# Performance work log

Measured on AMD Instinct MI355X. Metric: run time of the kernel, lower is better.

The kernel has to match this reference:

```python
import jax
import jax.numpy as jnp
from jax import lax
import numpy as np

D_MODEL = 4096
BATCH = 2
SEQ = 4096
DEPTH = 2

MEM_LEN = 256
CONV_W = 4
RMS_EPS = 1e-6
W_A = D_MODEL // 2
NB_A = 8
BS_A = W_A // NB_A
LRU_C = 8.0
W_B = D_MODEL // 2
N_B = 64
H_B = W_B // N_B
R_W = 96
R_A = 96
RWKV_GN_EPS = 64e-5
B_SHIFT_W = 3 * W_B + R_W + R_A
W_C = D_MODEL // 2
H_C = 4
DV_C = W_C // H_C
DQK_C = DV_C // 2
QK_W = H_C * DQK_C
CHUNK = 64
MLSTM_GN_EPS = 1e-6
H_X = 4
DH_X = 128
W_X = H_X * DH_X
N_BRANCH = 4
IN_SIZES = (W_A, W_A, B_SHIFT_W, W_B, 2 * QK_W, W_C, W_C, W_C, 2 * H_C, W_X, W_X, N_BRANCH * D_MODEL)
C_IN = sum(IN_SIZES)


F32 = jnp.float32


def rmsnorm(x, g, eps=RMS_EPS):
    xf = x.astype(F32)
    y = xf * lax.rsqrt(jnp.mean(xf * xf, axis=-1, keepdims=True) + eps)
    return (y * g.astype(F32)).astype(x.dtype)


def head_layernorm(y, w, b, eps):
    mu = jnp.mean(y, axis=-1, keepdims=True)
    yc = y - mu
    var = jnp.mean(yc * yc, axis=-1, keepdims=True)
    out = (yc * lax.rsqrt(var + eps)).reshape(y.shape[0], y.shape[1], -1) * w.astype(F32)
    if b is not None:
        out = out + b.astype(F32)
    return out


def causal_dwconv(u, w, b):
    k_w = w.shape[0]
    s = u.shape[1]
    up = jnp.pad(u, ((0, 0), (k_w - 1, 0), (0, 0)))
    return sum(up[:, j:j + s] * w[j] for j in range(k_w)) + b


def token_shift(p, mu):
    prev = jnp.pad(p, ((0, 0), (1, 0), (0, 0)))[:, :-1]
    return p + (prev - p) * mu


def _lin_combine(left, right):
    a1, b1 = left
    a2, b2 = right
    return a1 * a2, a2 * b1 + b2


def rg_lru_branch(u_in, gate, conv_w, conv_b, w_a, b_a, w_x, b_x, lam):
    bsz, s, _ = u_in.shape
    u = causal_dwconv(u_in, conv_w, conv_b)
    ub = u.reshape(bsz, s, NB_A, BS_A)
    r = jax.nn.sigmoid(jnp.einsum('bsnc,ncd->bsnd', ub, w_a).reshape(bsz, s, W_A) + b_a)
    i = jax.nn.sigmoid(jnp.einsum('bsnc,ncd->bsnd', ub, w_x).reshape(bsz, s, W_A) + b_x)
    log_a = (-LRU_C * r.astype(F32) * jax.nn.softplus(-lam.astype(F32)))
    a = jnp.exp(log_a)
    mult = jnp.sqrt(-jnp.expm1(2.0 * log_a))
    bterm = mult * (i * u).astype(F32)
    _, h = lax.associative_scan(_lin_combine, (a, bterm), axis=1)
    return (h * jax.nn.silu(gate.astype(F32))).astype(u_in.dtype)


def rwkv7_branch(p, gate, mu, w0, w_up, a0, a_up, k_k, k_a, r_k, gn_w, gn_b):
    bsz, s, _ = p.shape
    q = token_shift(p, mu)
    r, k, v, wd, ad = jnp.split(q, [W_B, 2 * W_B, 3 * W_B, 3 * W_B + R_W], axis=-1)
    w_log = -jax.nn.softplus(-(w0 + jnp.tanh(wd) @ w_up)) - 0.5
    decay = jnp.exp(-jnp.exp(w_log.astype(F32)))
    a = jax.nn.sigmoid(a0 + ad @ a_up)

    def heads(t):
        return t.astype(F32).reshape(bsz, s, H_B, N_B)

    r, k, v, decay, a = heads(r), heads(k), heads(v), heads(decay), heads(a)
    kk = k * k_k.astype(F32).reshape(H_B, N_B)
    kk = kk / jnp.maximum(jnp.sqrt(jnp.sum(kk * kk, axis=-1, keepdims=True)), 1e-12)
    k = k * (1.0 + (a - 1.0) * k_a.astype(F32).reshape(H_B, N_B))
    kka = kk * a

    def step(state, inp):
        r_t, w_t, k_t, v_t, kk_t, kka_t = inp
        sa = jnp.einsum('bhij,bhj->bhi', state, kk_t)
        state = (state * w_t[:, :, None, :] - sa[..., None] * kka_t[:, :, None, :]
                 + v_t[..., None] * k_t[:, :, None, :])
        return state, jnp.einsum('bhij,bhj->bhi', state, r_t)

    xs = tuple(jnp.moveaxis(t, 1, 0) for t in (r, decay, k, v, kk, kka))
    state0 = jnp.zeros((bsz, H_B, N_B, N_B), F32)
    _, y = lax.scan(step, state0, xs)
    y = head_layernorm(jnp.moveaxis(y, 0, 1), gn_w, gn_b, RWKV_GN_EPS)
    bonus = (jnp.sum(r * k * r_k.astype(F32), axis=-1, keepdims=True) * v).reshape(bsz, s, W_B)
    return ((y + bonus) * jax.nn.silu(gate.astype(F32))).astype(p.dtype)


def mlstm_branch(qk_in, v_in, o_in, gate, if_in, conv_w, conv_b, b_i, b_f, gn_w):
    bsz, s, _ = v_in.shape
    n_chunks = s // CHUNK
    qk = jax.nn.silu(causal_dwconv(qk_in, conv_w, conv_b))
    q, k = jnp.split(qk, 2, axis=-1)
    q = q.reshape(bsz, s, H_C, DQK_C)
    k = k.reshape(bsz, s, H_C, DQK_C) * (DQK_C ** -0.5)
    v = v_in.reshape(bsz, s, H_C, DV_C)
    i_pre, f_pre = jnp.split(if_in, 2, axis=-1)
    log_i = (i_pre + b_i).astype(F32)
    log_f = jax.nn.log_sigmoid((f_pre + b_f).astype(F32))

    def to_chunks(t):
        t = t.astype(F32).reshape(bsz, n_chunks, CHUNK, H_C, *t.shape[3:])
        return jnp.moveaxis(t, (1, 3), (0, 2))

    causal = jnp.tril(jnp.ones((CHUNK, CHUNK), dtype=bool))

    def chunk_step(carry, inp):
        c_st, n_st, m_st = carry
        qc, kc, vc, li, lf = inp
        bcum = jnp.cumsum(lf, axis=-1)
        g_tot = bcum[..., -1]
        dmat = bcum[..., :, None] - bcum[..., None, :] + li[..., None, :]
        dmat = jnp.where(causal, dmat, -jnp.inf)
        inter = bcum + m_st[..., None]
        m_t = jnp.maximum(inter, jnp.max(dmat, axis=-1))
        w_intra = jnp.exp(dmat - m_t[..., None])
        w_inter = jnp.exp(inter - m_t)
        sc = jnp.einsum('bhld,bhsd->bhls', qc, kc) * w_intra
        num = (w_inter[..., None] * jnp.einsum('bhld,bhde->bhle', qc, c_st)
               + jnp.einsum('bhls,bhse->bhle', sc, vc))
        den = w_inter * jnp.einsum('bhld,bhd->bhl', qc, n_st) + jnp.sum(sc, axis=-1)
        h = num / jnp.maximum(jnp.abs(den), jnp.exp(-m_t))[..., None]
        le = g_tot[..., None] - bcum + li
        m_new = jnp.maximum(g_tot + m_st, jnp.max(le, axis=-1))
        keep = jnp.exp(g_tot + m_st - m_new)
        wk = jnp.exp(le - m_new[..., None])
        c_st = keep[..., None, None] * c_st + jnp.einsum('bhs,bhsd,bhse->bhde', wk, kc, vc)
        n_st = keep[..., None] * n_st + jnp.einsum('bhs,bhsd->bhd', wk, kc)
        return (c_st, n_st, m_new), h

    c0 = jnp.zeros((bsz, H_C, DQK_C, DV_C), F32)
    n0 = jnp.zeros((bsz, H_C, DQK_C), F32)
    m0 = jnp.full((bsz, H_C), -jnp.inf, F32)
    _, h = lax.scan(chunk_step, (c0, n0, m0), tuple(to_chunks(t) for t in (q, k, v, log_i, log_f)))
    h = jnp.moveaxis(h, (0, 2), (1, 3)).reshape(bsz, s, H_C, DV_C)
    o = jax.nn.sigmoid(o_in.astype(F32)).reshape(bsz, s, H_C, DV_C)
    hn = head_layernorm(h * o, gn_w, None, MLSTM_GN_EPS)
    return (hn * jax.nn.silu(gate.astype(F32))).astype(v_in.dtype)


def memory_xattn_branch(q_in, gate, mem_n, w_kv):
    bsz, s, _ = q_in.shape
    m_len = mem_n.shape[1]
    k, v = jnp.split(mem_n @ w_kv, 2, axis=-1)
    k = k.reshape(bsz, m_len, H_X, DH_X)
    v = v.reshape(bsz, m_len, H_X, DH_X)
    q = q_in.reshape(bsz, s, H_X, DH_X)
    logits = jnp.einsum('bshd,bmhd->bhsm', q, k).astype(F32) * (DH_X ** -0.5)
    probs = jax.nn.softmax(logits, axis=-1).astype(v.dtype)
    o = jnp.einsum('bhsm,bmhd->bshd', probs, v).reshape(bsz, s, W_X)
    return (o * jax.nn.silu(gate)).astype(q_in.dtype)


def hybrid_layer(x, mem, norm_g, mem_norm_g, w_in,
                 lru_conv_w, lru_conv_b, lru_wa, lru_ba, lru_wx, lru_bx, lru_lambda,
                 rwkv_mu, rwkv_w0, rwkv_w_up, rwkv_a0, rwkv_a_up, rwkv_k_k, rwkv_k_a, rwkv_r_k,
                 rwkv_gn_w, rwkv_gn_b,
                 mlstm_conv_w, mlstm_conv_b, mlstm_b_i, mlstm_b_f, mlstm_gn_w,
                 xattn_w_kv, w_branch_a, w_branch_b, w_branch_c, w_branch_x, w_out):
    bsz, s, d = x.shape
    h = rmsnorm(x, norm_g)
    proj = h @ w_in
    cuts = [int(c) for c in np.cumsum(IN_SIZES)[:-1]]
    (a_x, a_g, b_s, b_g, c_qk, c_v, c_o, c_g, c_if, x_q, x_g,
     gate_logits) = jnp.split(proj, cuts, axis=-1)
    y_a = rg_lru_branch(a_x, a_g, lru_conv_w, lru_conv_b, lru_wa, lru_ba, lru_wx, lru_bx, lru_lambda)
    y_b = rwkv7_branch(b_s, b_g, rwkv_mu, rwkv_w0, rwkv_w_up, rwkv_a0, rwkv_a_up,
                       rwkv_k_k, rwkv_k_a, rwkv_r_k, rwkv_gn_w, rwkv_gn_b)
    y_c = mlstm_branch(c_qk, c_v, c_o, c_g, c_if, mlstm_conv_w, mlstm_conv_b,
                       mlstm_b_i, mlstm_b_f, mlstm_gn_w)
    y_x = memory_xattn_branch(x_q, x_g, rmsnorm(mem, mem_norm_g), xattn_w_kv)
    gates = jax.nn.sigmoid(gate_logits.reshape(bsz, s, N_BRANCH, d))
    merged = (gates[:, :, 0] * (y_a @ w_branch_a) + gates[:, :, 1] * (y_b @ w_branch_b)
              + gates[:, :, 2] * (y_c @ w_branch_c) + gates[:, :, 3] * (y_x @ w_branch_x))
    return x + merged @ w_out


def setup_inputs(seed: int = 0) -> dict:
    key = jax.random.key(seed)
    ks = iter(jax.random.split(key, 40))
    L, D = DEPTH, D_MODEL

    def nrm(shape, scale):
        return scale * jax.random.normal(next(ks), shape, F32)

    def uni(shape, lo, hi):
        return jax.random.uniform(next(ks), shape, F32, lo, hi)

    u_lru = uni((L, W_A), 0.9, 0.999) ** (1.0 / LRU_C)
    lru_lambda = jnp.log(u_lru) - jnp.log1p(-u_lru)
    return {
        'x': nrm((BATCH, SEQ, D), 1.0),
        'mem': nrm((BATCH, MEM_LEN, D), 1.0),
        'norm_g': 1.0 + nrm((L, D), 0.01),
        'mem_norm_g': 1.0 + nrm((L, D), 0.01),
        'w_in': nrm((L, D, C_IN), D ** -0.5),
        'lru_conv_w': nrm((L, CONV_W, W_A), CONV_W ** -0.5),
        'lru_conv_b': nrm((L, W_A), 0.01),
        'lru_wa': nrm((L, NB_A, BS_A, BS_A), BS_A ** -0.5),
        'lru_ba': nrm((L, W_A), 0.01),
        'lru_wx': nrm((L, NB_A, BS_A, BS_A), BS_A ** -0.5),
        'lru_bx': nrm((L, W_A), 0.01),
        'lru_lambda': lru_lambda,
        'rwkv_mu': uni((L, B_SHIFT_W), 0.0, 1.0),
        'rwkv_w0': uni((L, W_B), -6.0, -1.0),
        'rwkv_w_up': nrm((L, R_W, W_B), 0.5 * R_W ** -0.5),
        'rwkv_a0': nrm((L, W_B), 0.1),
        'rwkv_a_up': nrm((L, R_A, W_B), R_A ** -0.5),
        'rwkv_k_k': 0.85 + nrm((L, W_B), 0.05),
        'rwkv_k_a': 1.0 + nrm((L, W_B), 0.05),
        'rwkv_r_k': nrm((L, H_B, N_B), 0.1),
        'rwkv_gn_w': 1.0 + nrm((L, W_B), 0.01),
        'rwkv_gn_b': nrm((L, W_B), 0.01),
        'mlstm_conv_w': nrm((L, CONV_W, 2 * QK_W), CONV_W ** -0.5),
        'mlstm_conv_b': nrm((L, 2 * QK_W), 0.01),
        'mlstm_b_i': nrm((L, H_C), 0.1),
        'mlstm_b_f': uni((L, H_C), 3.0, 6.0),
        'mlstm_gn_w': 1.0 + nrm((L, W_C), 0.01),
        'xattn_w_kv': nrm((L, D, 2 * W_X), D ** -0.5),
        'w_branch_a': nrm((L, W_A, D), W_A ** -0.5),
        'w_branch_b': nrm((L, W_B, D), W_B ** -0.5),
        'w_branch_c': nrm((L, W_C, D), W_C ** -0.5),
        'w_branch_x': nrm((L, W_X, D), W_X ** -0.5),
# ... rest of the reference not shown
```

## Files before the change

kernel.hip:

```cpp
#include <hip/hip_runtime.h>
#include <cstdio>
#include <cstdint>

#ifndef MK_PER_PHASE
#define MK_PER_PHASE 0
#endif

#define LAS __attribute__((address_space(3)))
#define GAS __attribute__((address_space(1)))
typedef unsigned short bf16;
typedef short bf16x8 __attribute__((ext_vector_type(8)));
typedef short s16x4 __attribute__((ext_vector_type(4)));
typedef float f32x4 __attribute__((ext_vector_type(4)));
typedef float f32x2 __attribute__((ext_vector_type(2)));
typedef unsigned u32x4 __attribute__((ext_vector_type(4)));
typedef unsigned u32x2 __attribute__((ext_vector_type(2)));
typedef int i32x4 __attribute__((ext_vector_type(4)));

constexpr int D = 4096, NBATCH = 2, SEQ = 4096, M = NBATCH * SEQ, DEPTH = 2, MEML = 256, MM = NBATCH * MEML;
constexpr int CIN = 38088;
constexpr int NPJ = 38400;
constexpr int PC_AX = 0, PC_AG = 2048, PC_BR = 4096, PC_BK = 6144, PC_BV = 8192, PC_BWD = 10240, PC_BAD = 10368, PC_BG = 10496,
              PC_CQK = 12544, PC_CV = 14592, PC_CG = 16640, PC_XQ = 18688, PC_XG = 19200, PC_IF = 19712, PC_CO = 19968, PC_GATE = 22016;
constexpr int PN_IF = PC_IF / 256;
// ... 376 lines not shown
        const char* base = (const char*)GL + ((size_t)(u.pm * 256 + wr * 64) * ldg + br * 4096 + u.pn * 256) * 2;
#pragma unroll
        for (int ai = 0; ai < 2; ++ai) { u32x4 g[16];
#pragma unroll
            for (int m = 0; m < 4; ++m) { const char* pm_ = base + (size_t)(ai * 128 + m * 16) * (ldg * 2); gl2_issue(g[4 * m], g[4 * m + 1], pm_, voff); gl2_issue(g[4 * m + 2], g[4 * m + 3], pm_ + 8192, voff); }
            GL_WAIT16(g);
#pragma unroll
            for (int m = 0; m < 4; ++m)
#pragma unroll
                for (int bj = 0; bj < 2; ++bj) { float f0[8], f1[8]; unpack8(g[4 * m + bj], f0); unpack8(g[4 * m + 2 + bj], f1);
#pragma unroll
                    for (int n = 0; n < 2; ++n)
#pragma unroll
                        for (int j = 0; j < 4; ++j) { const int q = 4 * n + j; acc[ai][bj][m][n][j] *= (1.0f + __expf(-f1[q])) * __builtin_amdgcn_rcpf(1.0f + __expf(-f0[q])); } } }
    }
    __device__ __forceinline__ void operator()(const f32x4 (&acc)[2][2][4][2], const pg8::Unit& u, int wr, int wc, int fr, int fq) const {
        const int row0 = u.pm * 256 + wr * 64 + fr, col0 = u.pn * 256 + wc * 32 + 8 * fq;
        const unsigned voff = (unsigned)(fr * (ldg * 2) + (wc * 32 + 8 * fq) * 2);
        const char* base = (const char*)GL + ((size_t)(u.pm * 256 + wr * 64) * ldg + 3 * 4096 + u.pn * 256) * 2;
#pragma unroll
        for (int ai = 0; ai < 2; ++ai) { u32x4 g[8];
#pragma unroll
            for (int m = 0; m < 4; ++m) gl2_issue(g[2 * m], g[2 * m + 1], base + (size_t)(ai * 128 + m * 16) * (ldg * 2), voff);
            GL_WAIT8(g);
#pragma unroll
            for (int m = 0; m < 4; ++m) { const int row = row0 + ai * 128 + m * 16;
#pragma unroll
                for (int bj = 0; bj < 2; ++bj) { float f[8]; unpack8(g[2 * m + bj], f);
                    const f32x4 v0 = acc[ai][bj][m][0], v1 = acc[ai][bj][m][1];
                    u32x4 w; w.x = cvt_pk_bf16(v0[0] * sigm(f[0]), v0[1] * sigm(f[1])); w.y = cvt_pk_bf16(v0[2] * sigm(f[2]), v0[3] * sigm(f[3]));
                    w.z = cvt_pk_bf16(v1[0] * sigm(f[4]), v1[1] * sigm(f[5])); w.w = cvt_pk_bf16(v1[2] * sigm(f[6]), v1[3] * sigm(f[7]));
                    *(u32x4*)(O + (size_t)row * 4096 + col0 + bj * 128) = w; } } }
    }
};
struct EpiOut {
    static constexpr bool PERM = false, HOOK = false;
    const float* XI; float* XO;
    __device__ __forceinline__ void operator()(const f32x4 (&acc)[2][2][4][2], const pg8::Unit& u, int wr, int wc, int fr, int fq) const {
        const int row0 = u.pm * 256 + wr * 64 + fr, col0 = u.pn * 256 + wc * 32 + 4 * fq;
        const unsigned voff = (unsigned)(fr * 16384 + (wc * 32 + 4 * fq) * 4);
        const char* base = (const char*)XI + ((size_t)(u.pm * 256 + wr * 64) * 4096 + u.pn * 256) * 4;
#pragma unroll
        for (int ai = 0; ai < 2; ++ai) { u32x4 g[16];
#pragma unroll
            for (int m = 0; m < 4; ++m) gl4f_issue(g[4 * m], g[4 * m + 1], g[4 * m + 2], g[4 * m + 3], base + (size_t)(ai * 128 + m * 16) * 16384, voff);
            GL_WAIT16(g);
#pragma unroll
            for (int m = 0; m < 4; ++m) { const size_t off = (size_t)(row0 + ai * 128 + m * 16) * 4096 + col0;
#pragma unroll
                for (int bj = 0; bj < 2; ++bj)
#pragma unroll
                    for (int n = 0; n < 2; ++n) { const f32x4 xi = __builtin_bit_cast(f32x4, g[4 * m + 2 * bj + n]); *(f32x4*)(XO + off + bj * 128 + n * 16) = xi + acc[ai][bj][m][n]; } } }
    }
};

struct Frame { LAS unsigned char* lds; int tid, lane, wave, bid, nblk; };
__device__ __forceinline__ Frame reframe(const Frame& G) { Frame F; F.lds = G.lds; F.wave = opaque_s(G.wave); F.lane = lane_id(); F.tid = F.wave * 64 + F.lane; F.bid = opaque_s(G.bid); F.nblk = opaque_s(G.nblk); return F; }

#define TR_PIN16(a, o) asm volatile("" : "+v"(a[o]), "+v"(a[o + 1]), "+v"(a[o + 2]), "+v"(a[o + 3]), "+v"(a[o + 4]), "+v"(a[o + 5]), "+v"(a[o + 6]), "+v"(a[o + 7]), "+v"(a[o + 8]), "+v"(a[o + 9]), "+v"(a[o + 10]), "+v"(a[o + 11]), "+v"(a[o + 12]), "+v"(a[o + 13]), "+v"(a[o + 14]), "+v"(a[o + 15]) :: "memory")
__device__ __forceinline__ void tr_load(float (&tv)[32], const float* W, size_t ldw, int k0, int n0, int lane) {
#pragma unroll
    for (int i = 0; i < 32; ++i) tv[i] = W[(size_t)(k0 + 2 * i + (lane >> 5)) * ldw + n0 + (lane & 31)];
}
__device__ __forceinline__ void tr_item(const float (&tv)[32], bf16* WT, size_t ldt, LAS float* scr, int k0, int n0, int lane) {
#pragma unroll
    for (int i = 0; i < 32; ++i) scr[(2 * i + (lane >> 5)) * 33 + (lane & 31)] = tv[i];
    LDS_WAIT(); asm volatile("" ::: "memory");
    const int c = lane & 7;
#pragma unroll
    for (int j = 0; j < 4; ++j) { const int n = (lane >> 3) + 8 * j; const LAS float* s = scr + (8 * c) * 33 + n;
        u32x4 o; o.x = pk2(s[0 * 33], s[1 * 33]); o.y = pk2(s[2 * 33], s[3 * 33]); o.z = pk2(s[4 * 33], s[5 * 33]); o.w = pk2(s[6 * 33], s[7 * 33]);
        *(u32x4*)(WT + (size_t)(n0 + n) * ldt + k0 + 8 * c) = o; }
    LDS_WAIT(); asm volatile("" ::: "memory");
}
__device__ __forceinline__ void tr_job(const Frame& F, const float* W, size_t ldw, int K, int ncols, bf16* WT, size_t ldt) {
    LAS float* scr = (LAS float*)(F.lds + F.wave * 16384);
    const int gw = F.bid * NWAVES + F.wave, NGW = F.nblk * NWAVES, nb = ncols / 32, items = (K / 64) * nb;
    for (int it = gw; it < items; it += 2 * NGW) { float tv[32], tn[32]; const int nx = it + NGW, nc = nx < items ? nx : it;
        tr_load(tv, W, ldw, 64 * (it / nb), 32 * (it % nb), F.lane); tr_load(tn, W, ldw, 64 * (nc / nb), 32 * (nc % nb), F.lane);
        TR_PIN16(tv, 0); TR_PIN16(tv, 16);
        tr_item(tv, WT, ldt, scr, 64 * (it / nb), 32 * (it % nb), F.lane);
        if (nx < items) tr_item(tn, WT, ldt, scr, 64 * (nx / nb), 32 * (nx % nb), F.lane); }
}
__device__ __forceinline__ void tr8_item(const float (&tv)[32], signed char* WT, const unsigned* cmax, LAS float* scr, int k0, int n0, int lane) {
#pragma unroll
    for (int i = 0; i < 32; ++i) scr[(2 * i + (lane >> 5)) * 33 + (lane & 31)] = tv[i];
    LDS_WAIT(); asm volatile("" ::: "memory");
    const int n = lane >> 1, hh = lane & 1; const float am = __uint_as_float(cmax[n0 + n]); const float inv = am > 0.f ? 127.0f / am : 0.f;
#pragma unroll
    for (int c = 0; c < 2; ++c) { const LAS float* sp = scr + (32 * hh + 16 * c) * 33 + n; unsigned wq[4];
#pragma unroll
        for (int q = 0; q < 4; ++q) { const int a0 = (int)rintf(sp[(4 * q) * 33] * inv), a1 = (int)rintf(sp[(4 * q + 1) * 33] * inv), a2 = (int)rintf(sp[(4 * q + 2) * 33] * inv), a3 = (int)rintf(sp[(4 * q + 3) * 33] * inv);
            wq[q] = (unsigned)(a0 & 255) | ((unsigned)(a1 & 255) << 8) | ((unsigned)(a2 & 255) << 16) | ((unsigned)(a3 & 255) << 24); }
        *(u32x4*)(WT + (size_t)(n0 + n) * 4096 + k0 + 32 * hh + 16 * c) = (u32x4){wq[0], wq[1], wq[2], wq[3]}; }
    LDS_WAIT(); asm volatile("" ::: "memory");
}
__device__ __forceinline__ void tr8_job(const Frame& F, const float* W, size_t ldw, int K, int ncols, signed char* WT, const unsigned* cmax) {
    LAS float* scr = (LAS float*)(F.lds + F.wave * 16384);
    const int gw = F.bid * NWAVES + F.wave, NGW = F.nblk * NWAVES, nb = ncols / 32, items = (K / 64) * nb;
    for (int it = gw; it < items; it += 2 * NGW) { float tv[32], tn[32]; const int nx = it + NGW, nc = nx < items ? nx : it;
        tr_load(tv, W, ldw, 64 * (it / nb), 32 * (it % nb), F.lane); tr_load(tn, W, ldw, 64 * (nc / nb), 32 * (nc % nb), F.lane);
        TR_PIN16(tv, 0); TR_PIN16(tv, 16);
        tr8_item(tv, WT, cmax, scr, 64 * (it / nb), 32 * (it % nb), F.lane);
        if (nx < items) tr8_item(tn, WT, cmax, scr, 64 * (nx / nb), 32 * (nx % nb), F.lane); }
}
__device__ __forceinline__ void phase_gate_absmax(const Frame& F0) {
    const Frame F = reframe(F0);
    unsigned* cmax = (unsigned*)(KWS() + WS_CTL) + CW_CMAX;
    const int gw = F.bid * NWAVES + F.wave, NGW = F.nblk * NWAVES, lane = F.lane, c4 = lane & 15, rsub = lane >> 4;
    for (int it = gw; it < DEPTH * (N8 / 64) * 32; it += NGW) { const int l = it / ((N8 / 64) * 32), g64 = (it >> 5) % (N8 / 64), kc = it & 31;
        const float* w = KIN(I_WIN) + (size_t)l * 4096 * CIN + (size_t)(kc * 128 + rsub) * CIN + (g64 < 32 ? 16576 + g64 * 64 : 21704 + (g64 - 32) * 64) + 4 * c4;
        f32x4 m = (f32x4){0.f, 0.f, 0.f, 0.f};
        for (int i0 = 0; i0 < 32; i0 += 16) { f32x4 tv[16];
#pragma unroll
            for (int i = 0; i < 16; ++i) tv[i] = *(const f32x4*)(w + (size_t)(4 * (i0 + i)) * CIN);
            asm volatile("" : "+v"(tv[0]), "+v"(tv[1]), "+v"(tv[2]), "+v"(tv[3]), "+v"(tv[4]), "+v"(tv[5]), "+v"(tv[6]), "+v"(tv[7]), "+v"(tv[8]), "+v"(tv[9]), "+v"(tv[10]), "+v"(tv[11]), "+v"(tv[12]), "+v"(tv[13]), "+v"(tv[14]), "+v"(tv[15]) :: "memory");
#pragma unroll
            for (int i = 0; i < 16; ++i) { m.x = fmaxf(m.x, fabsf(tv[i].x)); m.y = fmaxf(m.y, fabsf(tv[i].y)); m.z = fmaxf(m.z, fabsf(tv[i].z)); m.w = fmaxf(m.w, fabsf(tv[i].w)); } }
#pragma unroll
        for (int q = 0; q < 4; ++q) { float v = m[q]; v = fmaxf(v, __shfl_xor(v, 16)); v = fmaxf(v, __shfl_xor(v, 32)); m[q] = v; }
        if (lane < 16) { unsigned* cp = cmax + l * N8 + g64 * 64 + 4 * c4; atomicMax(cp, __float_as_uint(m.x)); atomicMax(cp + 1, __float_as_uint(m.y)); atomicMax(cp + 2, __float_as_uint(m.z)); atomicMax(cp + 3, __float_as_uint(m.w)); } }
}
__device__ __forceinline__ void rms_row_bf16(const float* x, const float* g, bf16* o, int lane, signed char* q8 = nullptr, float* qs = nullptr) {
    const f32x4* xr = (const f32x4*)x + lane; const f32x4* gr = (const f32x4*)g + lane; f32x4 v[16], gv[16]; float ss = 0.f;
#pragma unroll
    for (int j = 0; j < 16; ++j) v[j] = xr[64 * j];
#pragma unroll
    for (int j = 0; j < 16; ++j) gv[j] = gr[64 * j];
    asm volatile("" ::: "memory");
#pragma unroll
    for (int j = 0; j < 16; ++j) ss += (v[j].x * v[j].x + v[j].y * v[j].y) + (v[j].z * v[j].z + v[j].w * v[j].w);
    const float r = rsqrtf(wave_sum(ss) * (1.0f / 4096.0f) + 1e-6f);
    u32x2* o8 = (u32x2*)o + lane; float am = 0.f;
#pragma unroll
    for (int j = 0; j < 16; ++j) { const f32x4 gg = gv[j]; v[j] = (f32x4){v[j].x * r * gg.x, v[j].y * r * gg.y, v[j].z * r * gg.z, v[j].w * r * gg.w};
        u32x2 w; w.x = pk2(v[j].x, v[j].y); w.y = pk2(v[j].z, v[j].w); o8[64 * j] = w;
        am = fmaxf(fmaxf(am, fmaxf(fabsf(v[j].x), fabsf(v[j].y))), fmaxf(fabsf(v[j].z), fabsf(v[j].w))); }
    if (q8 != nullptr) {
        am = row16_max(am); am = fmaxf(am, __shfl_xor(am, 16)); am = fmaxf(am, __shfl_xor(am, 32));
        const float inv = am > 0.f ? 127.0f / am : 0.f; unsigned* q4 = (unsigned*)q8 + lane;
#pragma unroll
        for (int j = 0; j < 16; ++j) { const int a0 = (int)rintf(v[j].x * inv), a1 = (int)rintf(v[j].y * inv), a2 = (int)rintf(v[j].z * inv), a3 = (int)rintf(v[j].w * inv);
            q4[64 * j] = (unsigned)(a0 & 255) | ((unsigned)(a1 & 255) << 8) | ((unsigned)(a2 & 255) << 16) | ((unsigned)(a3 & 255) << 24); }
        if (lane == 0) *qs = am * (1.0f / 127.0f); }
}
__device__ __forceinline__ void rms_row_f32(const float* x, const float* g, float* o, int lane) {
    const f32x4* xr = (const f32x4*)x + lane; const f32x4* gr = (const f32x4*)g + lane; f32x4 v[16], gv[16]; float ss = 0.f;
#pragma unroll
    for (int j = 0; j < 16; ++j) v[j] = xr[64 * j];
#pragma unroll
    for (int j = 0; j < 16; ++j) gv[j] = gr[64 * j];
    asm volatile("" ::: "memory");
#pragma unroll
    for (int j = 0; j < 16; ++j) ss += (v[j].x * v[j].x + v[j].y * v[j].y) + (v[j].z * v[j].z + v[j].w * v[j].w);
    const float r = rsqrtf(wave_sum(ss) * (1.0f / 4096.0f) + 1e-6f);
    f32x4* o4 = (f32x4*)o + lane;
#pragma unroll
    for (int j = 0; j < 16; ++j) { const f32x4 gg = gv[j]; o4[64 * j] = (f32x4){v[j].x * r * gg.x, v[j].y * r * gg.y, v[j].z * r * gg.z, v[j].w * r * gg.w}; }
}

__device__ __forceinline__ void phase_convert_layer(const Frame& F0, int l, const int parts, const int vb, const int nvb) {
    Frame F = reframe(F0); F.bid = vb; F.nblk = nvb;
    unsigned char* wl = KWS() + WS_W + (size_t)l * SZ_WLAYER;
    bf16* WIN = (bf16*)(wl + WO_WIN); bf16* WCAT = (bf16*)(wl + WO_WCAT); bf16* WOUT = (bf16*)(wl + WO_WOUT); bf16* WKV = (bf16*)(wl + WO_WKV); bf16* WG = (bf16*)(wl + WO_WG); bf16* WL = (bf16*)(wl + WO_WL);
    const float* win = KIN(I_WIN) + (size_t)l * 4096 * CIN;
    if (parts & 2) {
    tr_job(F, win + 0, CIN, 4096, 4096, WIN + (size_t)0 * 4096, 4096);
    tr_job(F, win + 4096, CIN, 4096, 6144, WIN + (size_t)PC_BR * 4096, 4096);
    tr_job(F, win + 10240, CIN, 4096, 96, WIN + (size_t)PC_BWD * 4096, 4096);
    tr_job(F, win + 10336, CIN, 4096, 96, WIN + (size_t)PC_BAD * 4096, 4096);
    tr_job(F, win + 10432, CIN, 4096, 2048, WIN + (size_t)PC_BG * 4096, 4096);
    tr_job(F, win + 12480, CIN, 4096, 4096, WIN + (size_t)PC_CQK * 4096, 4096);
    tr_job(F, win + 18624, CIN, 4096, 2048, WIN + (size_t)PC_CG * 4096, 4096);
    tr_job(F, win + 20680, CIN, 4096, 1024, WIN + (size_t)PC_XQ * 4096, 4096);
    tr8_job(F, win + 16576, CIN, 4096, 2048, (signed char*)(WIN + (size_t)PC_I8 * 4096), (const unsigned*)(KWS() + WS_CTL) + CW_CMAX + l * N8);
    tr8_job(F, win + 21704, CIN, 4096, NGATE, (signed char*)(WIN + (size_t)PC_I8 * 4096) + (size_t)2048 * 4096, (const unsigned*)(KWS() + WS_CTL) + CW_CMAX + l * N8 + 2048);
    tr_job(F, KIN(I_WBA) + (size_t)l * 2048 * 4096, 4096, 2048, 4096, WCAT + YC_A, KCAT);
    tr_job(F, KIN(I_WBB) + (size_t)l * 2048 * 4096, 4096, 2048, 4096, WCAT + YC_B, KCAT);
    tr_job(F, KIN(I_WBC) + (size_t)l * 2048 * 4096, 4096, 2048, 4096, WCAT + YC_C, KCAT);
    tr_job(F, KIN(I_WBX) + (size_t)l * 512 * 4096, 4096, 512, 4096, WCAT + YC_X, KCAT);
    tr_job(F, KIN(I_WOUT) + (size_t)l * 4096 * 4096, 4096, 4096, 4096, WOUT, 4096);
    }
    if (parts & 1) tr_job(F, KIN(I_WKV) + (size_t)l * 4096 * 1024, 1024, 4096, 1024, WKV, 4096);
    if (parts & 2) {
    const size_t gt = (size_t)F.bid * NTHREADS + F.tid, NGT = (size_t)F.nblk * NTHREADS;
    for (size_t i = gt; i < (size_t)8 * 4096; i += NGT) { const int j = (int)(i >> 12), k = (int)(i & 4095); WIN[(size_t)(PC_IF + j) * 4096 + k] = (bf16)f2bf(win[(size_t)k * CIN + 20672 + j]); }
    for (size_t i = gt; i < (size_t)(32 + 32 + 248) * 4096; i += NGT) { const int r = (int)(i >> 12), k = (int)(i & 4095);
        const int row = r < 32 ? PC_BWD + 96 + r : (r < 64 ? PC_BAD + 96 + (r - 32) : PC_IF + 8 + (r - 64)); WIN[(size_t)row * 4096 + k] = 0; }
    const float* wa = KIN(I_LRU_WA) + (size_t)l * 8 * 256 * 256; const float* wx = KIN(I_LRU_WX) + (size_t)l * 8 * 256 * 256;
    for (size_t c = gt; c < (size_t)4096 * 32; c += NGT) { const int n = (int)(c >> 5), k0 = (int)(c & 31) * 8, pn = n >> 8, dd = n & 255, nb = pn >> 1, d = (pn & 1) * 128 + (dd & 127);
        const float* sp = (dd < 128 ? wa : wx) + ((size_t)nb * 256 + k0) * 256 + d; float v[8];
#pragma unroll
        for (int q = 0; q < 8; ++q) v[q] = sp[(size_t)q * 256];
        asm volatile("" : "+v"(v[0]), "+v"(v[1]), "+v"(v[2]), "+v"(v[3]), "+v"(v[4]), "+v"(v[5]), "+v"(v[6]), "+v"(v[7]) :: "memory");
        u32x4 o; o.x = pk2(v[0], v[1]); o.y = pk2(v[2], v[3]); o.z = pk2(v[4], v[5]); o.w = pk2(v[6], v[7]); *(u32x4*)(WG + (size_t)n * 256 + k0) = o; }
    const float* wup = KIN(I_WUP) + (size_t)l * 96 * 2048; const float* aup = KIN(I_AUP) + (size_t)l * 96 * 2048;
    for (size_t c = gt; c < (size_t)4096 * 32; c += NGT) { const int n = (int)(c >> 5), k0 = (int)(c & 31) * 8, pn = n >> 8, dd = n & 255, ch = pn * 128 + (dd & 127);
        const float* sp = nullptr; if (dd < 128) { if (k0 < 96) sp = wup + (size_t)k0 * 2048 + ch; } else { if (k0 >= 128 && k0 < 224) sp = aup + (size_t)(k0 - 128) * 2048 + ch; }
        u32x4 o = (u32x4){0u, 0u, 0u, 0u};
        if (sp != nullptr) { float v[8];
#pragma unroll
            for (int q = 0; q < 8; ++q) v[q] = sp[(size_t)q * 2048];
            asm volatile("" : "+v"(v[0]), "+v"(v[1]), "+v"(v[2]), "+v"(v[3]), "+v"(v[4]), "+v"(v[5]), "+v"(v[6]), "+v"(v[7]) :: "memory");
            o.x = pk2(v[0], v[1]); o.y = pk2(v[2], v[3]); o.z = pk2(v[4], v[5]); o.w = pk2(v[6], v[7]); }
        *(u32x4*)(WL + (size_t)n * 256 + k0) = o; }
    }
    if (parts & 1) {
    const int gw = F.bid * NWAVES + F.wave, NGW = F.nblk * NWAVES;
    bf16* MEMN = (bf16*)(KWS() + WS_MEMN) + (size_t)l * MM * 4096;
    for (int r = gw; r < MM; r += NGW) rms_row_bf16(KIN(I_MEM) + (size_t)r * 4096, KIN(I_MEMNORM_G) + (size_t)l * 4096, MEMN + (size_t)r * 4096, F.lane);
    }
}
__device__ __forceinline__ void phase_norm(const Frame& F0, const float* X, const float* g, bool final_out) {
    const Frame F = reframe(F0);
    const int gw = F.bid * NWAVES + F.wave, NGW = F.nblk * NWAVES;
    bf16* H = (bf16*)(KWS() + WS_H);
    for (int r = gw; r < M; r += NGW) { if (final_out) rms_row_f32(X + (size_t)r * 4096, g, KOUT() + (size_t)r * 4096, F.lane); else rms_row_bf16(X + (size_t)r * 4096, g, H + (size_t)r * 4096, F.lane, (signed char*)(KWS() + WS_H8) + (size_t)r * 4096, (float*)(KWS() + WS_HS) + r); }
}

__device__ __forceinline__ float logsigf_(float x) { return fminf(x, 0.f) - log1pf(__expf(-fabsf(x))); }
__device__ __forceinline__ void phase_prep(const Frame& F0, int l) {
    const Frame F = reframe(F0);
    const bf16* __restrict__ PROJ = (const bf16*)(KWS() + WS_PROJ);
    const size_t gt = (size_t)F.bid * NTHREADS + F.tid, NGT = (size_t)F.nblk * NTHREADS;
    bf16* __restrict__ U = (bf16*)(KWS() + WS_U); bf16* __restrict__ QC = (bf16*)(KWS() + WS_QC); bf16* __restrict__ KC = (bf16*)(KWS() + WS_KC);
    for (size_t id = gt; id < (size_t)2 * 256 * (M / 32); id += NGT) {
        const int which = (int)(id / ((size_t)256 * (M / 32))), rem = (int)(id % ((size_t)256 * (M / 32))), c8 = (rem & 255) * 8, t0 = (rem >> 8) * 32, ts0 = t0 & (SEQ - 1);
        const float* cw = (which == 0 ? KIN(I_LRU_CW) : KIN(I_MCW)) + (size_t)l * 4 * 2048 + c8; const float* cb = (which == 0 ? KIN(I_LRU_CB) : KIN(I_MCB)) + (size_t)l * 2048 + c8;
        const bf16* src = PROJ + (size_t)t0 * NPJ + (which == 0 ? PC_AX : PC_CQK) + c8;
        f32x4 wv[4][2];
#pragma unroll
        for (int j = 0; j < 4; ++j) { wv[j][0] = *(const f32x4*)(cw + j * 2048); wv[j][1] = *(const f32x4*)(cw + j * 2048 + 4); }
        const f32x4 b0 = *(const f32x4*)cb, b1 = *(const f32x4*)(cb + 4);
        u32x4 hw[3];
#pragma unroll
        for (int j = 0; j < 3; ++j) hw[j] = ts0 > 0 ? *(const u32x4*)(src - (size_t)(3 - j) * NPJ) : (u32x4){0u, 0u, 0u, 0u};
        float w0[8], w1[8], w2[8]; unpack8(hw[0], w0); unpack8(hw[1], w1); unpack8(hw[2], w2);
        const float sc = c8 < 1024 ? 1.0f : 0.0625f;
        for (int g = 0; g < 32; g += 8) { u32x4 x[8];
#pragma unroll
            for (int u = 0; u < 8; ++u) x[u] = *(const u32x4*)(src + (size_t)(g + u) * NPJ);
#pragma unroll
            for (int u = 0; u < 8; ++u) { float w3[8], a[8]; unpack8(x[u], w3);
#pragma unroll
                for (int q = 0; q < 8; ++q) a[q] = (q < 4 ? b0[q] : b1[q - 4]) + wv[0][q >> 2][q & 3] * w0[q] + wv[1][q >> 2][q & 3] * w1[q] + wv[2][q >> 2][q & 3] * w2[q] + wv[3][q >> 2][q & 3] * w3[q];
#pragma unroll
                for (int q = 0; q < 8; ++q) { w0[q] = w1[q]; w1[q] = w2[q]; w2[q] = w3[q]; }
                const size_t t = (size_t)t0 + g + u;
                if (which == 0) { u32x4 o; o.x = pk2(a[0], a[1]); o.y = pk2(a[2], a[3]); o.z = pk2(a[4], a[5]); o.w = pk2(a[6], a[7]); *(u32x4*)(U + t * 2048 + c8) = o; }
                else {
#pragma unroll
                    for (int q = 0; q < 8; ++q) a[q] = siluf_(a[q]) * sc;
                    u32x4 o; o.x = pk2(a[0], a[1]); o.y = pk2(a[2], a[3]); o.z = pk2(a[4], a[5]); o.w = pk2(a[6], a[7]);
                    if (c8 < 1024) *(u32x4*)(QC + t * 1024 + c8) = o; else *(u32x4*)(KC + t * 1024 + (c8 - 1024)) = o; } } }
    }
    bf16* LORA = (bf16*)(KWS() + WS_LORA); const float* mu = KIN(I_MU) + (size_t)l * 6336;
    for (size_t i = gt; i < (size_t)M * 32; i += NGT) { const int t = (int)(i >> 5), c8 = (int)(i & 31) * 8, ts = t & (SEQ - 1), seg = c8 >> 7, i0 = c8 & 127;
        u32x4 o = (u32x4){0u, 0u, 0u, 0u};
        if (i0 < 96) { const int pc = (seg == 0 ? PC_BWD : PC_BAD) + i0; const float* m8 = mu + 6144 + seg * 96 + i0;
// ... 365 lines not shown
}

constexpr int XA_ROW = 272, XA_K = 0, XA_V = 256 * XA_ROW, XA_END = 2 * 256 * XA_ROW, XA_PROW = 528;
static_assert(XA_END <= RING_BYTES && 8 * 16 * XA_PROW <= XA_V, "x-attn LDS");
__device__ __forceinline__ void xattn_item(const Frame& F, int l, const int item) {
    const bf16* PROJ = (const bf16*)(KWS() + WS_PROJ); const bf16* KV = (const bf16*)(KWS() + WS_KV) + (size_t)l * MM * 1024; bf16* Y = (bf16*)(KWS() + WS_Y);
    LAS unsigned char* lds = F.lds; const int lane = opaque_v(F.lane), w = F.wave, tid = w * 64 + lane, l15 = lane & 15, lg = lane >> 4;
    {
        const int b = item >> 7, hd = (item >> 5) & 3, qb = item & 31; const size_t row0 = (size_t)b * SEQ + qb * 128 + 16 * w;
        __syncthreads();
        { u32x4 kq[8], vq[8];
#pragma unroll
          for (int i = 0; i < 8; ++i) { const int p = tid + 512 * i, r = p >> 4, c16 = p & 15; const bf16* src = KV + (size_t)(b * MEML + r) * 1024 + hd * 128 + c16 * 8; kq[i] = *(const u32x4*)src; vq[i] = *(const u32x4*)(src + 512); }
          asm volatile("" : "+v"(kq[0]), "+v"(kq[1]), "+v"(kq[2]), "+v"(kq[3]), "+v"(kq[4]), "+v"(kq[5]), "+v"(kq[6]), "+v"(kq[7]), "+v"(vq[0]), "+v"(vq[1]), "+v"(vq[2]), "+v"(vq[3]), "+v"(vq[4]), "+v"(vq[5]), "+v"(vq[6]), "+v"(vq[7]) :: "memory");
#pragma unroll
          for (int i = 0; i < 8; ++i) { const int p = tid + 512 * i, r = p >> 4, c16 = p & 15; *(LAS u32x4*)(lds + XA_K + r * XA_ROW + c16 * 16) = kq[i]; *(LAS u32x4*)(lds + XA_V + r * XA_ROW + c16 * 16) = vq[i]; } }
        bf16x8 qf[4];
#pragma unroll
        for (int ks = 0; ks < 4; ++ks) qf[ks] = *(const bf16x8*)(PROJ + (row0 + l15) * NPJ + PC_XQ + hd * 128 + 32 * ks + 8 * lg);
        unsigned short xg[4][8];
#pragma unroll
        for (int j = 0; j < 4; ++j)
#pragma unroll
            for (int cc = 0; cc < 8; ++cc) xg[j][cc] = PROJ[(row0 + lg * 4 + j) * NPJ + PC_XG + hd * 128 + 16 * cc + l15];
        __syncthreads();
        f32x4 sacc[16];
#pragma unroll
        for (int ct = 0; ct < 16; ++ct) { sacc[ct] = (f32x4){0.f, 0.f, 0.f, 0.f};
#pragma unroll
            for (int ks = 0; ks < 4; ++ks) { const bf16x8 bfr = *(const LAS bf16x8*)(lds + XA_K + (16 * ct + l15) * XA_ROW + (32 * ks + 8 * lg) * 2);
                sacc[ct] = __builtin_amdgcn_mfma_f32_16x16x32_bf16(qf[ks], bfr, sacc[ct], 0, 0, 0); } }
        float mx[4], sm[4];
#pragma unroll
        for (int j = 0; j < 4; ++j) { float m = sacc[0][j];
#pragma unroll
            for (int ct = 1; ct < 16; ++ct) m = fmaxf(m, sacc[ct][j]);
            mx[j] = row16_max(m); sm[j] = 0.f; }
        __syncthreads();
        LAS unsigned char* pw = lds + XA_K + w * 16 * XA_PROW;
#pragma unroll
        for (int ct = 0; ct < 16; ++ct)
#pragma unroll
            for (int j = 0; j < 4; ++j) { const float p = __expf((sacc[ct][j] - mx[j]) * 0.08838834764831845f); sm[j] += p;
                *(LAS unsigned short*)(pw + (lg * 4 + j) * XA_PROW + (16 * ct + l15) * 2) = (unsigned short)f2bf(p); }
#pragma unroll
        for (int j = 0; j < 4; ++j) sm[j] = row16_sum(sm[j]);
        LDS_WAIT(); asm volatile("" ::: "memory");
        f32x4 oacc[8];
#pragma unroll
        for (int cc = 0; cc < 8; ++cc) oacc[cc] = (f32x4){0.f, 0.f, 0.f, 0.f};
#pragma unroll
        for (int ks = 0; ks < 8; ++ks) { const bf16x8 afr = *(const LAS bf16x8*)(pw + l15 * XA_PROW + (32 * ks + 8 * lg) * 2);
#pragma unroll
            for (int cc = 0; cc < 8; ++cc) { const LAS unsigned char* vp = lds + XA_V + (32 * ks + 8 * lg + (l15 >> 2)) * XA_ROW + (16 * cc + 4 * (l15 & 3)) * 2;
                const s16x4 lo = tr16(vp), hi = tr16(vp + 4 * XA_ROW); const bf16x8 bfr = __builtin_shufflevector(lo, hi, 0, 1, 2, 3, 4, 5, 6, 7);
                oacc[cc] = __builtin_amdgcn_mfma_f32_16x16x32_bf16(afr, bfr, oacc[cc], 0, 0, 0); } }
#pragma unroll
        for (int j = 0; j < 4; ++j) { const size_t row = row0 + lg * 4 + j; const float inv = __builtin_amdgcn_rcpf(sm[j]);
#pragma unroll
            for (int cc = 0; cc < 8; ++cc) { const int d = 16 * cc + l15; const float gate = siluf_(bf2f(xg[j][cc]));
                Y[row * KCAT + YC_X + hd * 128 + d] = (bf16)f2bf(oacc[cc][j] * inv * gate); } }
    }
    __syncthreads();
}

constexpr int NPL = 9, NPHASE = 2 + DEPTH * NPL;
struct Args { Ctx c; int ph_lo, ph_hi; };
template <unsigned PH_MASK> __global__ void __launch_bounds__(NTHREADS, 2) mega(Args args) {
    extern __shared__ __attribute__((aligned(16))) unsigned char lds_raw[];
    Frame F; F.lds = (LAS unsigned char*)lds_raw; F.wave = __builtin_amdgcn_readfirstlane((int)threadIdx.x >> 6); F.lane = lane_id(); F.tid = F.wave * 64 + F.lane; F.bid = blockIdx.x; F.nblk = gridDim.x;
    volatile LAS unsigned* MISC = (volatile LAS unsigned*)(F.lds + MISC_OFF);
    if (F.tid < 16) MISC[F.tid] = 0u;
    __syncthreads();
    const int lo = args.ph_lo, hi = args.ph_hi;
    XcdBarrier bar; bar.bar = (unsigned*)(KWS() + WS_CTL) + CW_BAR; bar.st = MISC + 8;
    if (PH_MASK == 0x7FFu) { if (hi - lo > 1) xcd_barrier_setup(bar, F.wave); }
#ifndef PROBE_DUP
#define PROBE_DUP 0u
#endif
#define DUP(j) (((PROBE_DUP >> (j)) & 1u) ? 2 : 1)
#define IN(k) (lo <= (k) && (k) < hi)
#define EN(j) ((PH_MASK >> (j)) & 1u)
#define SEAM(k) do { if (PH_MASK == 0x7FFu) { if (IN(k) && IN((k) + 1)) xcd_barrier(bar, F.wave); } } while (0)
    if (IN(0) && EN(0)) for (int rep = 0; rep < DUP(0); ++rep) { phase_gate_absmax(F); phase_convert_layer(F, 0, 1, F.bid, F.nblk); phase_convert_layer(F, 1, 1, F.bid, F.nblk); phase_norm(F, KIN(I_X), KIN(I_NORM_G), false); }
    SEAM(0);
    if (IN(1) && EN(1)) for (int rep = 0; rep < DUP(1); ++rep) { phase_convert_layer(F, 0, 2, F.bid, F.nblk); if (!CONV1_IN_QUEUE) phase_convert_layer(F, 1, 2, F.bid, F.nblk); }
    SEAM(1);
    for (int l0 = 0; l0 < DEPTH; ++l0) {
        const int l = opaque_s(l0);
        const int pb = 2 + l * NPL;
        if (IN(pb + 0) && EN(2)) for (int rep = 0; rep < DUP(2); ++rep) {
            if (l == 0) {
                for (int l2 = 0; l2 < DEPTH; ++l2) { unsigned char* ws = KWS(); unsigned char* wl2 = ws + WS_W + (size_t)l2 * SZ_WLAYER;
                    pg8::Gemm g{(const char*)(ws + WS_MEMN) + (size_t)l2 * MM * 4096 * 2, (const char*)(wl2 + WO_WKV)};
                    EpiProj<1024, false> E{(bf16*)(ws + WS_KV) + (size_t)l2 * MM * 1024, nullptr};
                    const int cc = F.bid - (F.nblk - 16) - 8 * l2;
                    pg8::gemm_phase<pg8::Geo<8192, 8192, 4096, MM / 256, 4>, EpiProj<1024, false>>(F.lds, g, 8, (cc >= 0 && cc < 8) ? cc : 1000, F.wave, E); }
            }
            unsigned char* ws = KWS(); unsigned char* wl = ws + WS_W + (size_t)l * SZ_WLAYER;
            { pg8::Gemm g{(const char*)(ws + WS_H), (const char*)(wl + WO_WIN)};
              EpiProj<NPJ, true> E{(bf16*)(ws + WS_PROJ), (float*)(ws + WS_IFB)};
              pg8::gemm_phase<pg8::Geo<8192, 8192, 4096, M / 256, PN_I8>, EpiProj<NPJ, true>>(F.lds, g, F.nblk, F.bid, F.wave, E); }
            { pg8::Gemm g{(const char*)(ws + WS_H8), (const char*)(wl + WO_WIN) + (size_t)PC_I8 * 8192};
              EpiGate8 E{(bf16*)(ws + WS_PROJ) + PC_I8, (const float*)(ws + WS_HS), (const unsigned*)(ws + WS_CTL) + CW_CMAX + l * N8};
              pg8::gemm_phase<pg8::Geo<4096, 4096, 2048, M / 256, N8 / 256, 0, 0, true>, EpiGate8>(F.lds, g, F.nblk, F.bid, F.wave, E); }
        }
        SEAM(pb + 0);
        if (IN(pb + 1) && EN(3)) for (int rep = 0; rep < DUP(3); ++rep) { phase_prep(F, l); }
        SEAM(pb + 1);
        if (IN(pb + 2) && EN(4)) for (int rep = 0; rep < DUP(4); ++rep) {
            { unsigned char* ws = KWS(); unsigned char* wl = ws + WS_W + (size_t)l * SZ_WLAYER;
              pg8::Gemm g{(const char*)(ws + WS_U), (const char*)(wl + WO_WG)};
              EpiLru E{(const bf16*)(ws + WS_U), (float*)(ws + WS_LA), (float*)(ws + WS_LB), KIN(I_LRU_BA) + (size_t)l * 2048, KIN(I_LRU_BX) + (size_t)l * 2048, KIN(I_LRU_LAM) + (size_t)l * 2048};
              pg8::gemm_phase<pg8::Geo<4096, 512, 256, M / 256, 16, 1, 512>, EpiLru>(F.lds, g, F.nblk, F.bid, F.wave, E); }
            { unsigned char* ws = KWS(); unsigned char* wl = ws + WS_W + (size_t)l * SZ_WLAYER;
              pg8::Gemm g{(const char*)(ws + WS_LORA), (const char*)(wl + WO_WL)};
              EpiLora E{(float*)(ws + WS_RV), (float*)(ws + WS_AA), KIN(I_W0) + (size_t)l * 2048, KIN(I_A0) + (size_t)l * 2048};
              pg8::gemm_phase<pg8::Geo<512, 512, 256, M / 256, 16>, EpiLora>(F.lds, g, F.nblk, F.bid, F.wave, E); }
        }
        SEAM(pb + 2);
        if (IN(pb + 3) && EN(5)) for (int rep = 0; rep < DUP(5); ++rep) { phase_rwkv_vec(F, l); phase_lru_scan1(F); }
        SEAM(pb + 3);
        if (IN(pb + 4) && EN(6)) {
            for (int rep = 0; rep < DUP(6); ++rep) phase_rwkv_rec(F, F.bid, F.nblk);
#ifdef PROBE_Q
            phase_mlstm(F, l, (unsigned*)(KWS() + WS_CTL) + CW_QUEUE + 64 * l + 32, PROBE_Q_LO, PROBE_Q_HI);
#endif
            phase_mlstm(F, l, (unsigned*)(KWS() + WS_CTL) + CW_QUEUE + 64 * l);
        }
        SEAM(pb + 4);
        if (IN(pb + 5) && EN(7)) for (int rep = 0; rep < DUP(7); ++rep) { phase_rwkv_post(F, l); }
        SEAM(pb + 5);
        if (IN(pb + 6) && EN(8)) for (int rep = 0; rep < DUP(8); ++rep) {
            unsigned char* ws = KWS(); unsigned char* wl = ws + WS_W + (size_t)l * SZ_WLAYER;
            pg8::Gemm g{(const char*)(ws + WS_Y), (const char*)(wl + WO_WCAT)};
            EpiMerge E{(const bf16*)(ws + WS_PROJ) + PC_GATE, (bf16*)(ws + WS_MERGED)};
            pg8::gemm_phase<pg8::Geo<KCAT * 2, KCAT * 2, KCAT, M / 256, 16>, EpiMerge>(F.lds, g, F.nblk, F.bid, F.wave, E);
        }
        SEAM(pb + 6);
        if (IN(pb + 7) && EN(9)) for (int rep = 0; rep < ((l == 0) ? DUP(9) : 1); ++rep) {
            unsigned char* ws = KWS(); unsigned char* wl = ws + WS_W + (size_t)l * SZ_WLAYER;
            pg8::Gemm g{(const char*)(ws + WS_MERGED), (const char*)(wl + WO_WOUT)};
            EpiOut E{(l == 0) ? KIN(I_X) : (const float*)(ws + WS_X1), (float*)(ws + WS_X1)};
            pg8::gemm_phase<pg8::Geo<8192, 8192, 4096, M / 256, 16>, EpiOut>(F.lds, g, F.nblk, F.bid, F.wave, E);
        }
        SEAM(pb + 7);
        if (IN(pb + 8) && EN(10)) { const float* X1 = (const float*)(KWS() + WS_X1); if (l + 1 < DEPTH) phase_norm(F, X1, KIN(I_NORM_G) + (size_t)(l + 1) * 4096, false); else phase_norm(F, X1, KIN(I_FNG), true); }
        SEAM(pb + 8);
    }
#undef IN
#undef SEAM
}

typedef void (*kern_t)(Args);
static kern_t phase_kernel(int p) {
    const int j = p < 2 ? p : 2 + (p - 2) % NPL;
    switch (j) { case 0: return mega<1u << 0>; case 1: return mega<1u << 1>; case 2: return mega<1u << 2>; case 3: return mega<1u << 3>; case 4: return mega<1u << 4>; case 5: return mega<1u << 5>;
                 case 6: return mega<1u << 6>; case 7: return mega<1u << 7>; case 8: return mega<1u << 8>; case 9: return mega<1u << 9>; default: return mega<1u << 10>; }
}
extern "C" void kernel_launch(void* const* d_in, const int* in_sizes, int n_in, void* d_out, int out_size, void* d_ws, size_t ws_size, hipStream_t stream) {
    static int grid = 0;
    if (grid == 0) {
        if (n_in != 34 || ws_size < WS_END) { fprintf(stderr, "kernel_launch: unexpected problem (n_in %d, ws %zu, need %zu)\n", n_in, ws_size, (size_t)WS_END); grid = -1; return; }
        int dev = 0, cus = 0;
        if (hipGetDevice(&dev) != hipSuccess || hipDeviceGetAttribute(&cus, hipDeviceAttributeMultiprocessorCount, dev) != hipSuccess) { grid = -1; return; }
#if MK_PER_PHASE
        for (int p = 0; p < 2 + NPL; ++p) if (hipFuncSetAttribute((const void*)phase_kernel(p), hipFuncAttributeMaxDynamicSharedMemorySize, LDS_BYTES) != hipSuccess) { fprintf(stderr, "kernel_launch: hipFuncSetAttribute failed\n"); grid = -1; return; }
#else
        if (hipFuncSetAttribute((const void*)mega<0x7FFu>, hipFuncAttributeMaxDynamicSharedMemorySize, LDS_BYTES) != hipSuccess) { fprintf(stderr, "kernel_launch: hipFuncSetAttribute failed\n"); grid = -1; return; }
#endif
// ... 22 lines not shown
```

Measured before the change: 7.208 ms.

## Fuse gate absmax into strip-wise int8 transpose and merge conversion phases

The separate global absmax pass over the gate weights, with its atomicMax into a control buffer, is replaced by per-block strips. Each block computes the column max for its 32-column strip in LDS, stores it, and immediately quantizes and transposes that strip. Phase 1 of weight conversion is folded into phase 0 through a dynamic atomic work queue, which removes one grid-wide barrier seam. The cost is extra __syncthreads per strip and queue-counter atomics, and correctness depends on the queue counter being reset and on the CONV_NVB and phase-3 semantics being defined elsewhere.

```diff
diff --git a/kernel.hip b/kernel.hip
--- a/kernel.hip
+++ b/kernel.hip
@@ -482,11 +482,11 @@
         tr_item(tv, WT, ldt, scr, 64 * (it / nb), 32 * (it % nb), F.lane);
         if (nx < items) tr_item(tn, WT, ldt, scr, 64 * (nx / nb), 32 * (nx % nb), F.lane); }
 }
-__device__ __forceinline__ void tr8_item(const float (&tv)[32], signed char* WT, const unsigned* cmax, LAS float* scr, int k0, int n0, int lane) {
+__device__ __forceinline__ void tr8_item(const float (&tv)[32], signed char* WT, const float inv, LAS float* scr, int k0, int n0, int lane) {
 #pragma unroll
     for (int i = 0; i < 32; ++i) scr[(2 * i + (lane >> 5)) * 33 + (lane & 31)] = tv[i];
     LDS_WAIT(); asm volatile("" ::: "memory");
-    const int n = lane >> 1, hh = lane & 1; const float am = __uint_as_float(cmax[n0 + n]); const float inv = am > 0.f ? 127.0f / am : 0.f;
+    const int n = lane >> 1, hh = lane & 1;
 #pragma unroll
     for (int c = 0; c < 2; ++c) { const LAS float* sp = scr + (32 * hh + 16 * c) * 33 + n; unsigned wq[4];
 #pragma unroll
@@ -495,31 +495,32 @@
         *(u32x4*)(WT + (size_t)(n0 + n) * 4096 + k0 + 32 * hh + 16 * c) = (u32x4){wq[0], wq[1], wq[2], wq[3]}; }
     LDS_WAIT(); asm volatile("" ::: "memory");
 }
-__device__ __forceinline__ void tr8_job(const Frame& F, const float* W, size_t ldw, int K, int ncols, signed char* WT, const unsigned* cmax) {
-    LAS float* scr = (LAS float*)(F.lds + F.wave * 16384);
-    const int gw = F.bid * NWAVES + F.wave, NGW = F.nblk * NWAVES, nb = ncols / 32, items = (K / 64) * nb;
-    for (int it = gw; it < items; it += 2 * NGW) { float tv[32], tn[32]; const int nx = it + NGW, nc = nx < items ? nx : it;
-        tr_load(tv, W, ldw, 64 * (it / nb), 32 * (it % nb), F.lane); tr_load(tn, W, ldw, 64 * (nc / nb), 32 * (nc % nb), F.lane);
-        TR_PIN16(tv, 0); TR_PIN16(tv, 16);
-        tr8_item(tv, WT, cmax, scr, 64 * (it / nb), 32 * (it % nb), F.lane);
-        if (nx < items) tr8_item(tn, WT, cmax, scr, 64 * (nx / nb), 32 * (nx % nb), F.lane); }
-}
-__device__ __forceinline__ void phase_gate_absmax(const Frame& F0) {
-    const Frame F = reframe(F0);
-    unsigned* cmax = (unsigned*)(KWS() + WS_CTL) + CW_CMAX;
-    const int gw = F.bid * NWAVES + F.wave, NGW = F.nblk * NWAVES, lane = F.lane, c4 = lane & 15, rsub = lane >> 4;
-    for (int it = gw; it < DEPTH * (N8 / 64) * 32; it += NGW) { const int l = it / ((N8 / 64) * 32), g64 = (it >> 5) % (N8 / 64), kc = it & 31;
-        const float* w = KIN(I_WIN) + (size_t)l * 4096 * CIN + (size_t)(kc * 128 + rsub) * CIN + (g64 < 32 ? 16576 + g64 * 64 : 21704 + (g64 - 32) * 64) + 4 * c4;
-        f32x4 m = (f32x4){0.f, 0.f, 0.f, 0.f};
-        for (int i0 = 0; i0 < 32; i0 += 16) { f32x4 tv[16];
-#pragma unroll
-            for (int i = 0; i < 16; ++i) tv[i] = *(const f32x4*)(w + (size_t)(4 * (i0 + i)) * CIN);
-            asm volatile("" : "+v"(tv[0]), "+v"(tv[1]), "+v"(tv[2]), "+v"(tv[3]), "+v"(tv[4]), "+v"(tv[5]), "+v"(tv[6]), "+v"(tv[7]), "+v"(tv[8]), "+v"(tv[9]), "+v"(tv[10]), "+v"(tv[11]), "+v"(tv[12]), "+v"(tv[13]), "+v"(tv[14]), "+v"(tv[15]) :: "memory");
-#pragma unroll
-            for (int i = 0; i < 16; ++i) { m.x = fmaxf(m.x, fabsf(tv[i].x)); m.y = fmaxf(m.y, fabsf(tv[i].y)); m.z = fmaxf(m.z, fabsf(tv[i].z)); m.w = fmaxf(m.w, fabsf(tv[i].w)); } }
-#pragma unroll
-        for (int q = 0; q < 4; ++q) { float v = m[q]; v = fmaxf(v, __shfl_xor(v, 16)); v = fmaxf(v, __shfl_xor(v, 32)); m[q] = v; }
-        if (lane < 16) { unsigned* cp = cmax + l * N8 + g64 * 64 + 4 * c4; atomicMax(cp, __float_as_uint(m.x)); atomicMax(cp + 1, __float_as_uint(m.y)); atomicMax(cp + 2, __float_as_uint(m.z)); atomicMax(cp + 3, __float_as_uint(m.w)); } }
+__device__ __forceinline__ void gate8_strips(const Frame& F, const float* win, signed char* WT, unsigned* cmaxl, const int first, const int stride) {
+    LAS float* scr = (LAS float*)(F.lds + F.wave * 16384); LAS float* cm = (LAS float*)(F.lds + 8 * 16384);
+    const int lane = F.lane, w = F.wave, c8 = lane & 7, rsub = lane >> 3;
+    for (int strip = first; strip < N8 / 32; strip += stride) { const int n0 = strip * 32; const float* W = win + (n0 < 2048 ? 16576 + n0 : 21704 + (n0 - 2048));
+        { const float* wp = W + (size_t)(512 * w + rsub) * CIN + 4 * c8; f32x4 m = (f32x4){0.f, 0.f, 0.f, 0.f};
+          for (int i0 = 0; i0 < 64; i0 += 16) { f32x4 tv[16];
+#pragma unroll
+              for (int i = 0; i < 16; ++i) tv[i] = *(const f32x4*)(wp + (size_t)(8 * (i0 + i)) * CIN);
+              asm volatile("" : "+v"(tv[0]), "+v"(tv[1]), "+v"(tv[2]), "+v"(tv[3]), "+v"(tv[4]), "+v"(tv[5]), "+v"(tv[6]), "+v"(tv[7]), "+v"(tv[8]), "+v"(tv[9]), "+v"(tv[10]), "+v"(tv[11]), "+v"(tv[12]), "+v"(tv[13]), "+v"(tv[14]), "+v"(tv[15]) :: "memory");
+#pragma unroll
+              for (int i = 0; i < 16; ++i) { m.x = fmaxf(m.x, fabsf(tv[i].x)); m.y = fmaxf(m.y, fabsf(tv[i].y)); m.z = fmaxf(m.z, fabsf(tv[i].z)); m.w = fmaxf(m.w, fabsf(tv[i].w)); } }
+#pragma unroll
+          for (int q = 0; q < 4; ++q) { float v = m[q]; v = fmaxf(v, __shfl_xor(v, 8)); v = fmaxf(v, __shfl_xor(v, 16)); v = fmaxf(v, __shfl_xor(v, 32)); m[q] = v; }
+          __syncthreads();
+          if (lane < 8) { cm[w * 32 + 4 * c8] = m.x; cm[w * 32 + 4 * c8 + 1] = m.y; cm[w * 32 + 4 * c8 + 2] = m.z; cm[w * 32 + 4 * c8 + 3] = m.w; } }
+        __syncthreads();
+        float am = 0.f;
+#pragma unroll
+        for (int w2 = 0; w2 < 8; ++w2) am = fmaxf(am, cm[w2 * 32 + (lane >> 1)]);
+        if (w == 0 && (lane & 1) == 0) cmaxl[n0 + (lane >> 1)] = __float_as_uint(am);
+        const float inv = am > 0.f ? 127.0f / am : 0.f;
+        for (int kb = 0; kb < 8; kb += 2) { const int k0 = 512 * w + 64 * kb; float tv[32], tn[32];
+            tr_load(tv, W, CIN, k0, 0, lane); tr_load(tn, W, CIN, k0 + 64, 0, lane);
+            TR_PIN16(tv, 0); TR_PIN16(tv, 16);
+            tr8_item(tv, WT, inv, scr, k0, n0, lane); tr8_item(tn, WT, inv, scr, k0 + 64, n0, lane); }
+    }
 }
 __device__ __forceinline__ void rms_row_bf16(const float* x, const float* g, bf16* o, int lane, signed char* q8 = nullptr, float* qs = nullptr) {
     const f32x4* xr = (const f32x4*)x + lane; const f32x4* gr = (const f32x4*)g + lane; f32x4 v[16], gv[16]; float ss = 0.f;
@@ -573,8 +574,7 @@
     tr_job(F, win + 12480, CIN, 4096, 4096, WIN + (size_t)PC_CQK * 4096, 4096);
     tr_job(F, win + 18624, CIN, 4096, 2048, WIN + (size_t)PC_CG * 4096, 4096);
     tr_job(F, win + 20680, CIN, 4096, 1024, WIN + (size_t)PC_XQ * 4096, 4096);
-    tr8_job(F, win + 16576, CIN, 4096, 2048, (signed char*)(WIN + (size_t)PC_I8 * 4096), (const unsigned*)(KWS() + WS_CTL) + CW_CMAX + l * N8);
-    tr8_job(F, win + 21704, CIN, 4096, NGATE, (signed char*)(WIN + (size_t)PC_I8 * 4096) + (size_t)2048 * 4096, (const unsigned*)(KWS() + WS_CTL) + CW_CMAX + l * N8 + 2048);
+    gate8_strips(F, win, (signed char*)(WIN + (size_t)PC_I8 * 4096), (unsigned*)(KWS() + WS_CTL) + CW_CMAX + l * N8, F.bid, F.nblk);
     tr_job(F, KIN(I_WBA) + (size_t)l * 2048 * 4096, 4096, 2048, 4096, WCAT + YC_A, KCAT);
     tr_job(F, KIN(I_WBB) + (size_t)l * 2048 * 4096, 4096, 2048, 4096, WCAT + YC_B, KCAT);
     tr_job(F, KIN(I_WBC) + (size_t)l * 2048 * 4096, 4096, 2048, 4096, WCAT + YC_C, KCAT);
@@ -1106,10 +1106,11 @@
 #define IN(k) (lo <= (k) && (k) < hi)
 #define EN(j) ((PH_MASK >> (j)) & 1u)
 #define SEAM(k) do { if (PH_MASK == 0x7FFu) { if (IN(k) && IN((k) + 1)) xcd_barrier(bar, F.wave); } } while (0)
-    if (IN(0) && EN(0)) for (int rep = 0; rep < DUP(0); ++rep) { phase_gate_absmax(F); phase_convert_layer(F, 0, 1, F.bid, F.nblk); phase_convert_layer(F, 1, 1, F.bid, F.nblk); phase_norm(F, KIN(I_X), KIN(I_NORM_G), false); }
+    if (IN(0) && EN(0)) for (int rep = 0; rep < DUP(0); ++rep) { phase_convert_layer(F, 0, 1, F.bid, F.nblk); phase_convert_layer(F, 1, CONV1_IN_QUEUE ? 1 : 3, F.bid, F.nblk); phase_norm(F, KIN(I_X), KIN(I_NORM_G), false);
+        { unsigned* ctr = (unsigned*)(KWS() + WS_CTL) + CW_QUEUE + 128 + 16 * rep; volatile LAS unsigned* qs = MISC;
+          for (;;) { __syncthreads(); if (F.tid == 0) qs[0] = __hip_atomic_fetch_add(ctr, 1u, __ATOMIC_RELAXED, __HIP_MEMORY_SCOPE_AGENT); __syncthreads();
+              const int vb = (int)qs[0]; if (vb >= CONV_NVB) break; phase_convert_layer(F, 0, 2, vb, CONV_NVB); } } }
     SEAM(0);
-    if (IN(1) && EN(1)) for (int rep = 0; rep < DUP(1); ++rep) { phase_convert_layer(F, 0, 2, F.bid, F.nblk); if (!CONV1_IN_QUEUE) phase_convert_layer(F, 1, 2, F.bid, F.nblk); }
-    SEAM(1);
     for (int l0 = 0; l0 < DEPTH; ++l0) {
         const int l = opaque_s(l0);
         const int pb = 2 + l * NPL;
```

Result: no change. 7.144 ms (-0.9%).
